# Performance work log

Hardware: AMD Instinct MI355X
Metric: run time of the kernel (lower is better)

## Reference

```python
"""Hybrid parallel-head-group backbone for a diffusion / flow-matching generator.

Two layers of one trunk. Each layer: adaLN-modulated RMSNorm -> ONE combined input
projection whose columns are split among three token mixers run in parallel on the same
normalised input:
  A) multi-head latent attention (low-rank q and kv compression, decoupled shared rotary key),
  B) grouped-query attention with per-head RMS-normalised q/k and 2-D axial rotary positions,
  C) Conformer convolution module (pointwise GLU -> depthwise conv width 31 -> LayerNorm -> swish -> pointwise),
each multiplied by its own SiLU gate path (Mamba-style widening), concatenated over head groups,
and mapped by ONE output projection; gated residual add. Context tokens are an un-noised prefix
that share all layer weights, are modulated by c_ctx, and read only context tokens; latent
queries attend in one softmax over all latent keys plus all context keys.

Inputs: x (BATCH, SEQ, D_MODEL), c (BATCH, D_MODEL), ctx (BATCH, CTX_LEN, D_MODEL), c_ctx (D_MODEL,),
plus per-layer parameters stacked on a leading DEPTH axis.
Output: latent stream (BATCH, SEQ, D_MODEL).
"""
import jax, jax.numpy as jnp
from jax import lax

D_MODEL = 1024
BATCH = 8
SEQ = 4096
DEPTH = 2

CTX_LEN = 256
GRID_W = 64
Q_BLOCK = 128
ROPE_THETA = 10000.0
EPS = 1e-6

MLA_HEADS = 6
MLA_Q_RANK = 256
MLA_KV_RANK = 128
MLA_NOPE = 64
MLA_ROPE = 32
MLA_V = 64
MLA_WIDTH = MLA_HEADS * MLA_V
GQA_HEADS = 6
GQA_KV_HEADS = 2
GQA_HEAD_DIM = 64
GQA_WIDTH = GQA_HEADS * GQA_HEAD_DIM
CONV_CH = 256
CONV_K = 31
MIX_WIDTH = MLA_WIDTH + GQA_WIDTH + CONV_CH

L_MLA_KV = 0
L_MLA_KR = L_MLA_KV + MLA_KV_RANK
L_GQA_K = L_MLA_KR + MLA_ROPE
L_GQA_V = L_GQA_K + GQA_KV_HEADS * GQA_HEAD_DIM
KV_COLS = L_GQA_V + GQA_KV_HEADS * GQA_HEAD_DIM
OFF_MLA_Q = 0
OFF_KV = OFF_MLA_Q + MLA_Q_RANK
OFF_GQA_Q = OFF_KV + KV_COLS
OFF_CONV = OFF_GQA_Q + GQA_WIDTH
OFF_GATE = OFF_CONV + 2 * CONV_CH
IN_COLS = OFF_GATE + MIX_WIDTH


def rms_norm(x, g):
    xf = x.astype(jnp.float32)
    y = xf * lax.rsqrt(jnp.mean(xf * xf, axis=-1, keepdims=True) + EPS)
    return (y * g.astype(jnp.float32)).astype(x.dtype)


def layer_norm(x, g, b):
    xf = x.astype(jnp.float32)
    mu = jnp.mean(xf, axis=-1, keepdims=True)
    var = jnp.mean(jnp.square(xf - mu), axis=-1, keepdims=True)
    y = (xf - mu) * lax.rsqrt(var + EPS) * g.astype(jnp.float32) + b.astype(jnp.float32)
    return y.astype(x.dtype)


def rope_1d(x, pos):
    half = x.shape[-1] // 2
    freqs = ROPE_THETA ** (-jnp.arange(half, dtype=jnp.float32) / half)
    ang = pos.astype(jnp.float32)[:, None] * freqs[None, :]
    cos = jnp.cos(ang)[None, :, None, :]
    sin = jnp.sin(ang)[None, :, None, :]
    xf = x.astype(jnp.float32)
    x1, x2 = xf[..., :half], xf[..., half:]
    return jnp.concatenate([x1 * cos - x2 * sin, x1 * sin + x2 * cos], axis=-1).astype(x.dtype)


def axial_rope(x, row, col):
    r = x.shape[-1] // 2
    return jnp.concatenate([rope_1d(x[..., :r], row), rope_1d(x[..., r:], col)], axis=-1)


def block_attention(q, k, v):
    """Bidirectional softmax attention swept over 128-query blocks.
    q (B,S,H,D), k (B,T,G,D), v (B,T,G,Dv) with H = G*R query heads per kv head.
    Returns (B, S, H*Dv)."""
    B, S, H, D = q.shape
    G = k.shape[2]
    R = H // G
    Dv = v.shape[-1]
    scale = D ** -0.5
    nblk = S // Q_BLOCK
    qb = q.reshape(B, nblk, Q_BLOCK, G, R, D).transpose(1, 0, 2, 3, 4, 5)

    def one_block(qi):
        s = jnp.einsum('bqgrd,bkgd->bgrqk', qi, k).astype(jnp.float32) * scale
        p = jax.nn.softmax(s, axis=-1).astype(v.dtype)
        return jnp.einsum('bgrqk,bkgv->bqgrv', p, v)

    o = lax.map(one_block, qb)
    return o.transpose(1, 0, 2, 3, 4, 5).reshape(B, S, H * Dv)


def mla_query(p, q_norm, w_uq, row, col):
    B, T = p.shape[:2]
    cq = rms_norm(p[..., OFF_MLA_Q:OFF_MLA_Q + MLA_Q_RANK], q_norm)
    q = (cq @ w_uq).reshape(B, T, MLA_HEADS, MLA_NOPE + MLA_ROPE)
    if row is not None:
        q = jnp.concatenate([q[..., :MLA_NOPE], axial_rope(q[..., MLA_NOPE:], row, col)], axis=-1)
    return q


def mla_keys_values(pkv, kv_norm, w_ukv, row, col):
    B, T = pkv.shape[:2]
    ckv = rms_norm(pkv[..., L_MLA_KV:L_MLA_KR], kv_norm)
    kv = (ckv @ w_ukv).reshape(B, T, MLA_HEADS, MLA_NOPE + MLA_V)
    k_nope, v = kv[..., :MLA_NOPE], kv[..., MLA_NOPE:]
    k_rope = pkv[..., L_MLA_KR:L_GQA_K][:, :, None, :]
    if row is not None:
        k_rope = axial_rope(k_rope, row, col)
    k_rope = jnp.broadcast_to(k_rope, (B, T, MLA_HEADS, MLA_ROPE))
    return jnp.concatenate([k_nope, k_rope], axis=-1), v


def gqa_query(p, q_norm, row, col):
    B, T = p.shape[:2]
    q = rms_norm(p[..., OFF_GQA_Q:OFF_CONV].reshape(B, T, GQA_HEADS, GQA_HEAD_DIM), q_norm)
    if row is not None:
        q = axial_rope(q, row, col)
    return q


def gqa_keys_values(pkv, k_norm, row, col):
    B, T = pkv.shape[:2]
    k = rms_norm(pkv[..., L_GQA_K:L_GQA_V].reshape(B, T, GQA_KV_HEADS, GQA_HEAD_DIM), k_norm)
    if row is not None:
        k = axial_rope(k, row, col)
    v = pkv[..., L_GQA_V:KV_COLS].reshape(B, T, GQA_KV_HEADS, GQA_HEAD_DIM)
    return k, v


def conformer_conv(u, dw_w, dw_b, ln_w, ln_b, pw_w, pw_b):
    a, g = jnp.split(u, 2, axis=-1)
    y = a * jax.nn.sigmoid(g)
    y = lax.conv_general_dilated(
        y, dw_w[:, None, :], window_strides=(1,),
        padding=((CONV_K // 2, CONV_K // 2),),
        dimension_numbers=('NWC', 'WIO', 'NWC'),
        feature_group_count=CONV_CH) + dw_b
    y = jax.nn.silu(layer_norm(y, ln_w, ln_b))
    return y @ pw_w + pw_b


def hybrid_layer(x, ctx, c, c_ctx, row, col, last,
                 norm_w, w_mod, b_mod, w_in, mla_q_norm, mla_w_uq, mla_kv_norm, mla_w_ukv,
                 gqa_q_norm, gqa_k_norm, conv_dw_w, conv_dw_b, conv_ln_w, conv_ln_b,
                 conv_pw_w, conv_pw_b, w_out):
    shift, scale, gate = jnp.split(jax.nn.silu(c) @ w_mod + b_mod, 3, axis=-1)
    shift_c, scale_c, gate_c = jnp.split(jax.nn.silu(c_ctx) @ w_mod + b_mod, 3, axis=-1)
    h = rms_norm(x, norm_w) * (1.0 + scale[:, None, :]) + shift[:, None, :]
    hc = rms_norm(ctx, norm_w) * (1.0 + scale_c) + shift_c

    p = h @ w_in
    if last:
        pc_kv = hc @ w_in[:, OFF_KV:OFF_GQA_Q]
    else:
        pc = hc @ w_in
        pc_kv = pc[..., OFF_KV:OFF_GQA_Q]
    p_kv = p[..., OFF_KV:OFF_GQA_Q]

    k_mla_c, v_mla_c = mla_keys_values(pc_kv, mla_kv_norm, mla_w_ukv, None, None)
    k_gqa_c, v_gqa_c = gqa_keys_values(pc_kv, gqa_k_norm, None, None)

    k_mla, v_mla = mla_keys_values(p_kv, mla_kv_norm, mla_w_ukv, row, col)
    q_mla = mla_query(p, mla_q_norm, mla_w_uq, row, col)
    o_mla = block_attention(q_mla, jnp.concatenate([k_mla, k_mla_c], axis=1),
                            jnp.concatenate([v_mla, v_mla_c], axis=1))
    k_gqa, v_gqa = gqa_keys_values(p_kv, gqa_k_norm, row, col)
    q_gqa = gqa_query(p, gqa_q_norm, row, col)
    o_gqa = block_attention(q_gqa, jnp.concatenate([k_gqa, k_gqa_c], axis=1),
                            jnp.concatenate([v_gqa, v_gqa_c], axis=1))
    o_conv = conformer_conv(p[..., OFF_CONV:OFF_GATE], conv_dw_w, conv_dw_b,
                            conv_ln_w, conv_ln_b, conv_pw_w, conv_pw_b)
    y = jnp.concatenate([o_mla, o_gqa, o_conv], axis=-1) * jax.nn.silu(p[..., OFF_GATE:])
    x_new = x + gate[:, None, :] * (y @ w_out)

    if last:
        return x_new, ctx

    oc_mla = block_attention(mla_query(pc, mla_q_norm, mla_w_uq, None, None), k_mla_c, v_mla_c)
    oc_gqa = block_attention(gqa_query(pc, gqa_q_norm, None, None), k_gqa_c, v_gqa_c)
    oc_conv = conformer_conv(pc[..., OFF_CONV:OFF_GATE], conv_dw_w, conv_dw_b,
                             conv_ln_w, conv_ln_b, conv_pw_w, conv_pw_b)
    yc = jnp.concatenate([oc_mla, oc_gqa, oc_conv], axis=-1) * jax.nn.silu(pc[..., OFF_GATE:])
    ctx_new = ctx + gate_c * (yc @ w_out)
    return x_new, ctx_new


def setup_inputs(seed: int = 0) -> dict:
    key = jax.random.key(seed)
    ks = jax.random.split(key, 24)
    f32 = jnp.float32
    nrm = lambda k, shape, s: jax.random.normal(k, shape, f32) * s
    L, D = DEPTH, D_MODEL
    return {
        'x': nrm(ks[0], (BATCH, SEQ, D), 1.0),
        'c': nrm(ks[1], (BATCH, D), 1.0),
        'ctx': nrm(ks[2], (BATCH, CTX_LEN, D), 1.0),
        'c_ctx': nrm(ks[3], (D,), 1.0),
        'norm_w': 1.0 + nrm(ks[4], (L, D), 0.05),
        'w_mod': nrm(ks[5], (L, D, 3 * D), 0.5 * D ** -0.5),
        'b_mod': nrm(ks[6], (L, 3 * D), 0.02),
        'w_in': nrm(ks[7], (L, D, IN_COLS), D ** -0.5),
        'mla_q_norm': 1.0 + nrm(ks[8], (L, MLA_Q_RANK), 0.05),
        'mla_w_uq': nrm(ks[9], (L, MLA_Q_RANK, MLA_HEADS * (MLA_NOPE + MLA_ROPE)), MLA_Q_RANK ** -0.5),
        'mla_kv_norm': 1.0 + nrm(ks[10], (L, MLA_KV_RANK), 0.05),
        'mla_w_ukv': nrm(ks[11], (L, MLA_KV_RANK, MLA_HEADS * (MLA_NOPE + MLA_V)), MLA_KV_RANK ** -0.5),
        'gqa_q_norm': 1.0 + nrm(ks[12], (L, GQA_HEAD_DIM), 0.05),
        'gqa_k_norm': 1.0 + nrm(ks[13], (L, GQA_HEAD_DIM), 0.05),
        'conv_dw_w': nrm(ks[14], (L, CONV_K, CONV_CH), CONV_K ** -0.5),
        'conv_dw_b': nrm(ks[15], (L, CONV_CH), 0.02),
        'conv_ln_w': 1.0 + nrm(ks[16], (L, CONV_CH), 0.05),
        'conv_ln_b': nrm(ks[17], (L, CONV_CH), 0.02),
        'conv_pw_w': nrm(ks[18], (L, CONV_CH, CONV_CH), CONV_CH ** -0.5),
        'conv_pw_b': nrm(ks[19], (L, CONV_CH), 0.02),
        'w_out': nrm(ks[20], (L, MIX_WIDTH, D), MIX_WIDTH ** -0.5),
        'final_norm_w': 1.0 + nrm(ks[21], (D,), 0.05),
    }


def reference(x, c, ctx, c_ctx, norm_w, w_mod, b_mod, w_in, mla_q_norm, mla_w_uq, mla_kv_norm,
              mla_w_ukv, gqa_q_norm, gqa_k_norm, conv_dw_w, conv_dw_b, conv_ln_w, conv_ln_b,
              conv_pw_w, conv_pw_b, w_out, final_norm_w):
    S = x.shape[1]
    rows = S // GRID_W
    row = jnp.repeat(jnp.arange(rows, dtype=jnp.int32), GRID_W)
    col = jnp.tile(jnp.arange(GRID_W, dtype=jnp.int32), rows)
    for l in range(DEPTH):
        x, ctx = hybrid_layer(
            x, ctx, c, c_ctx, row, col, l == DEPTH - 1,
            norm_w[l], w_mod[l], b_mod[l], w_in[l], mla_q_norm[l], mla_w_uq[l],
            mla_kv_norm[l], mla_w_ukv[l], gqa_q_norm[l], gqa_k_norm[l],
            conv_dw_w[l], conv_dw_b[l], conv_ln_w[l], conv_ln_b[l],
            conv_pw_w[l], conv_pw_b[l], w_out[l])
    return rms_norm(x, final_norm_w)
```

## Files before the change

kernel.hip:

```cpp
#include <hip/hip_runtime.h>
#include <hip/hip_cooperative_groups.h>
#include <cstdio>
#include <cstdint>
namespace cg = cooperative_groups;

#define DEVI __device__ __forceinline__
typedef unsigned short bfu;
typedef __attribute__((ext_vector_type(8))) short bf16x8;
typedef __attribute__((ext_vector_type(4))) short s16x4;
typedef __attribute__((ext_vector_type(16))) float f32x16;
typedef __attribute__((ext_vector_type(4))) float f32x4;
typedef __attribute__((ext_vector_type(4))) unsigned u32x4;
typedef __attribute__((ext_vector_type(2))) unsigned u32x2;

constexpr int NB = 8, SEQ = 4096, DM = 1024, CTX = 256, TK = SEQ + CTX;
constexpr int ML = NB * SEQ, MC = NB * CTX, MT = ML + MC;
constexpr int INC = 2592, INP = 2816;
constexpr int NTHR = 512;
constexpr float EPS = 1e-6f;
constexpr float LOG2E = 1.4426950408889634f;
constexpr float QS_M = 0.10206207261596575f * LOG2E;
constexpr float QS_G = 0.125f * LOG2E;
constexpr int PC_MLAQ = 0, PC_KV = 256, PC_KR = 384, PC_GK = 416, PC_GV = 544, PC_GQ = 672, PC_CONV = 1056, PC_GATE = 1568;

// ... 444 lines not shown
            float xn = x * rsqrtf(ss * (1.f / 64.f) + EPS) * gq;
            float pn = swz_xor<16>(xn);
            float o = firstg ? (xn * cs - pn * sn) : (pn * sn + xn * cs);
            Qg[((size_t)(b * 6 + h) * TK + t) * 64 + lane] = f2bf(o * QS_G);
          }
        }
#pragma unroll
        for (int g = 0; g < 2; ++g) {
          float x = bf2f(xk[q][g]);
          float ss = wsum(x * x);
          float xn = x * rsqrtf(ss * (1.f / 64.f) + EPS) * gk;
          float pn = swz_xor<16>(xn);
          float o = firstg ? (xn * cs - pn * sn) : (pn * sn + xn * cs);
          Kg[((size_t)(b * 2 + g) * TK + t) * 64 + lane] = f2bf(o);
          Vg[((size_t)(b * 2 + g) * TK + t) * 64 + lane] = xvv[q][g];
        }
        {
          const int e = lane & 31;
          float x = bf2f(xkr[q]);
          float pn = swz_xor<8>(x);
          float o = !(e & 8) ? (x * c2m[q] - pn * s2m[q]) : (pn * s2m[q] + x * c2m[q]);
          const bfu ob = f2bf(o);
          const int hb = lane >> 5;
#pragma unroll
          for (int hh = 0; hh < 3; ++hh) Km[((size_t)(b * 6 + hh * 2 + hb) * TK + t) * 96 + 64 + e] = ob;
        }
      }
    }
  }
  float* yb = reinterpret_cast<float*>(lds);
  float* ob = yb + 62 * 256;
  bfu* z = reinterpret_cast<bfu*>(P.ws + O_Z);
  const int ntl = NB * 128, ntc = last ? 0 : NB * 8;
  const int c = tid & 255, hf = tid >> 8;
  for (int tile = blockIdx.x; tile < ntl + ntc; tile += gridDim.x) {
    int rowbase, seqlen, t0;
    if (tile < ntl) { const int b = tile >> 7; rowbase = b * SEQ; seqlen = SEQ; t0 = (tile & 127) * 32; }
    else { const int tt = tile - ntl; const int b = tt >> 3; rowbase = ML + b * CTX; seqlen = CTX; t0 = (tt & 7) * 32; }
    __syncthreads();
    for (int idx = tid; idx < 62 * 32; idx += NTHR) {
      const int tr = idx >> 5, ch = idx & 31, tt = t0 - 15 + tr;
      f32x4 o0 = {0.f, 0.f, 0.f, 0.f}, o1 = {0.f, 0.f, 0.f, 0.f};
      if (tt >= 0 && tt < seqlen) {
        const bfu* pr = pbuf + (size_t)(rowbase + tt) * INC + PC_CONV + ch * 8;
        u32x4 a = *reinterpret_cast<const u32x4*>(pr), g = *reinterpret_cast<const u32x4*>(pr + 256);
#pragma unroll
        for (int j = 0; j < 4; ++j) {
          float al = bflo(a[j]), ah = bfhi(a[j]), gl = bflo(g[j]), gh = bfhi(g[j]);
          float yl = al * __builtin_amdgcn_rcpf(1.f + __expf(-gl)), yh = ah * __builtin_amdgcn_rcpf(1.f + __expf(-gh));
          if (j < 2) { o0[j * 2] = yl; o0[j * 2 + 1] = yh; } else { o1[(j - 2) * 2] = yl; o1[(j - 2) * 2 + 1] = yh; }
        }
      }
      *reinterpret_cast<f32x4*>(yb + tr * 256 + ch * 8) = o0;
      *reinterpret_cast<f32x4*>(yb + tr * 256 + ch * 8 + 4) = o1;
    }
    __syncthreads();
    {
      float acc[16];
      const float bias = P.conv_dw_b[layer * 256 + c];
#pragma unroll
      for (int i = 0; i < 16; ++i) acc[i] = bias;
      const float* wp = P.conv_dw_w + (size_t)layer * 31 * 256 + c;
      const float* yp = yb + (hf * 16) * 256 + c;
#pragma unroll
      for (int j = 0; j < 46; ++j) {
        const float yv = yp[j * 256];
#pragma unroll
        for (int i = 0; i < 16; ++i) {
          const int tap = j - i;
          if (tap >= 0 && tap < 31) acc[i] += wp[tap * 256] * yv;
        }
      }
#pragma unroll
      for (int i = 0; i < 16; ++i) ob[(hf * 16 + i) * 256 + c] = acc[i];
    }
    __syncthreads();
    {
      const f32x4 lw = *reinterpret_cast<const f32x4*>(P.conv_ln_w + layer * 256 + lane * 4);
      const f32x4 lb = *reinterpret_cast<const f32x4*>(P.conv_ln_b + layer * 256 + lane * 4);
#pragma unroll
      for (int q = 0; q < 4; ++q) {
        const int tok = wid * 4 + q;
        f32x4 v = *reinterpret_cast<const f32x4*>(ob + tok * 256 + lane * 4);
        const float mu = wsum(v[0] + v[1] + v[2] + v[3]) * (1.f / 256.f);
        const float d0 = v[0] - mu, d1 = v[1] - mu, d2 = v[2] - mu, d3 = v[3] - mu;
        const float var = wsum(d0 * d0 + d1 * d1 + d2 * d2 + d3 * d3) * (1.f / 256.f);
        const float rs = rsqrtf(var + EPS);
        const float n0 = siluf(d0 * rs * lw[0] + lb[0]), n1 = siluf(d1 * rs * lw[1] + lb[1]), n2 = siluf(d2 * rs * lw[2] + lb[2]), n3 = siluf(d3 * rs * lw[3] + lb[3]);
        u32x2 w = {pk2(n0, n1), pk2(n2, n3)};
        *reinterpret_cast<u32x2*>(z + (size_t)(rowbase + t0 + tok) * 256 + lane * 4) = w;
      }
    }
  }
  __syncthreads();
}

DEVI void phase_gemm_mid(int wv, const Params& P, int layer, bool last, char* lds) {
  const int tid = otid(wv);
  const bfu* pbuf = reinterpret_cast<const bfu*>(P.ws + O_P);
  const bfu* Wuq = reinterpret_cast<const bfu*>(P.ws + O_WUQ + layer * SZ_WUQ);
  const bfu* Wukv = reinterpret_cast<const bfu*>(P.ws + O_WUKV + layer * SZ_WUKV);
  const bfu* Wpw = reinterpret_cast<const bfu*>(P.ws + O_WPW + layer * SZ_WPW);
  const bfu* z = reinterpret_cast<const bfu*>(P.ws + O_Z);
  constexpr int PANELS = MT / 256, SUB = 13;
  int grp, loc, per, ngrp; blk_group(grp, loc, per, ngrp);
  const int PG = PANELS / ngrp, g0 = grp * PG;
  const NextTile none{nullptr, nullptr, 0, 0, 0, 0, false};
  for (int tl = loc; tl < PG * SUB; tl += per) {
    const int pm = g0 + tl / SUB, sub = tl % SUB, m0 = pm * 256;
    const bool ctxp = m0 >= ML;
    u32x4 ra[4], rb[2];
    if (sub < 5) { if (!(last && ctxp)) gemm_tile<EPI_Q, 2>(pbuf + PC_MLAQ, INC, Wuq, 256, 256, m0, sub * 128, lds, P, layer, tid, ra, rb, false, none); }
    else if (sub < 11) gemm_tile<EPI_KV, 2>(pbuf + PC_KV, INC, Wukv, 128, 128, m0, (sub - 5) * 128, lds, P, layer, tid, ra, rb, false, none);
    else { if (!(last && ctxp)) gemm_tile<EPI_CONV, 2>(z, 256, Wpw, 256, 256, m0, (sub - 11) * 128, lds, P, layer, tid, ra, rb, false, none); }
  }
}

DEVI int v_st(int k, int c) { return ((k >> 3) * 2 + (c >> 5)) * 512 + ((k & 7) * 32 + (c & 31)) * 2; }
DEVI int v_rd_base(int lane) { return ((lane & 3) << 3) | (((lane >> 2) & 3) << 6) | (((lane >> 4) & 1) << 5) | (((lane >> 5) & 1) << 8); }
constexpr int v_rd_off(int d0, int ks, int half) { return d0 * 512 + ks * 2048 + half * 1024; }
template <int OFF> DEVI s16x4 tr_read(int vb) {
  s16x4 r; asm volatile("ds_read_b64_tr_b16 %0, %1 offset:%2" : "=&v"(r) : "v"(vb), "i"(OFF) : "memory"); return r;
}
#define SBAR() __builtin_amdgcn_sched_barrier(0)

DEVI void pv_all(f32x16& oa, f32x16& ob, int vb, bf16x8 pa0, bf16x8 pa1, bf16x8 pa2, bf16x8 pa3) {
#define PK(L, H) (bf16x8){L[0], L[1], L[2], L[3], H[0], H[1], H[2], H[3]}
  const s16x4 a0 = tr_read<v_rd_off(0, 0, 0)>(vb), b0 = tr_read<v_rd_off(0, 0, 1)>(vb), c0 = tr_read<v_rd_off(1, 0, 0)>(vb), d0 = tr_read<v_rd_off(1, 0, 1)>(vb);
  const s16x4 a1 = tr_read<v_rd_off(0, 1, 0)>(vb), b1 = tr_read<v_rd_off(0, 1, 1)>(vb), c1 = tr_read<v_rd_off(1, 1, 0)>(vb), d1 = tr_read<v_rd_off(1, 1, 1)>(vb);
  const s16x4 a2 = tr_read<v_rd_off(0, 2, 0)>(vb), b2 = tr_read<v_rd_off(0, 2, 1)>(vb), c2 = tr_read<v_rd_off(1, 2, 0)>(vb), d2 = tr_read<v_rd_off(1, 2, 1)>(vb);
  const s16x4 a3 = tr_read<v_rd_off(0, 3, 0)>(vb), b3 = tr_read<v_rd_off(0, 3, 1)>(vb), c3 = tr_read<v_rd_off(1, 3, 0)>(vb), d3 = tr_read<v_rd_off(1, 3, 1)>(vb);
  asm volatile("s_waitcnt lgkmcnt(0)" ::: "memory"); SBAR();
  oa = mfma32(PK(a0, b0), pa0, oa); ob = mfma32(PK(c0, d0), pa0, ob);
  oa = mfma32(PK(a1, b1), pa1, oa); ob = mfma32(PK(c1, d1), pa1, ob);
  oa = mfma32(PK(a2, b2), pa2, oa); ob = mfma32(PK(c2, d2), pa2, ob);
  oa = mfma32(PK(a3, b3), pa3, oa); ob = mfma32(PK(c3, d3), pa3, ob);
#undef PK
}

template <bool FAST> DEVI void partialSM(f32x16& p0, f32x16& p1, float& m_reg, float& alpha) {
  if constexpr (FAST) { alpha = 1.f; return; }
  float pmax = p0[0];
#pragma unroll
  for (int r = 1; r < 16; ++r) pmax = fmaxf(pmax, p0[r]);
#pragma unroll
  for (int r = 0; r < 16; ++r) pmax = fmaxf(pmax, p1[r]);
  { auto rr = __builtin_amdgcn_permlane32_swap(__float_as_uint(pmax), __float_as_uint(pmax), false, false);
    pmax = fmaxf(__uint_as_float(rr[0]), __uint_as_float(rr[1])); }
  if (__all(pmax <= m_reg)) { alpha = 1.f; }
  else { const float mn = fmaxf(m_reg, pmax); alpha = __builtin_amdgcn_exp2f(m_reg - mn); m_reg = mn; }
#pragma unroll
  for (int r = 0; r < 16; ++r) p0[r] = __builtin_amdgcn_exp2f(p0[r] - m_reg);
#pragma unroll
  for (int r = 0; r < 16; ++r) p1[r] = p1[r] - m_reg;
}
template <bool FAST> DEVI void finishSM(f32x16& p0, f32x16& p1, float alpha, float& l_reg, bf16x8& pa0, bf16x8& pa1, bf16x8& pa2, bf16x8& pa3) {
  if constexpr (FAST) {
#pragma unroll
    for (int r = 0; r < 16; ++r) p0[r] = __builtin_amdgcn_exp2f(p0[r]);
  }
#pragma unroll
  for (int r = 0; r < 16; ++r) p1[r] = __builtin_amdgcn_exp2f(p1[r]);
  float ps = 0.f;
#pragma unroll
  for (int r = 0; r < 16; ++r) ps += p0[r];
#pragma unroll
  for (int r = 0; r < 16; ++r) ps += p1[r];
  if constexpr (FAST) { l_reg += ps; }
  else {
  { auto rr = __builtin_amdgcn_permlane32_swap(__float_as_uint(ps), __float_as_uint(ps), false, false);
    ps = __uint_as_float(rr[0]) + __uint_as_float(rr[1]); }
  l_reg = l_reg * alpha + ps;
  }
#define PK8(P, BASE, OUT) do { u32x4 w = {cvtpk(P[BASE + 0], P[BASE + 1]), cvtpk(P[BASE + 2], P[BASE + 3]), cvtpk(P[BASE + 4], P[BASE + 5]), cvtpk(P[BASE + 6], P[BASE + 7])}; \
    OUT = *reinterpret_cast<bf16x8*>(&w); } while (0)
  PK8(p0, 0, pa0); PK8(p0, 8, pa1); PK8(p1, 0, pa2); PK8(p1, 8, pa3);
#undef PK8
}

template <int DQK>
DEVI void qkt(f32x16& p0, f32x16& p1, const char* Ks, const bf16x8* qr, int r32, int hi) {
  constexpr int KROW = DQK * 2 + 16, ND = DQK / 16;
#pragma unroll
  for (int r = 0; r < 16; ++r) { p0[r] = 0.f; p1[r] = 0.f; }
  const char* ka = Ks + r32 * KROW + hi * 16;
  const char* kb = Ks + (32 + r32) * KROW + hi * 16;
  bf16x8 x0 = *reinterpret_cast<const bf16x8*>(ka), x1 = *reinterpret_cast<const bf16x8*>(kb), y0, y1;
#pragma unroll
  for (int d0 = 0; d0 < ND; d0 += 2) {
    if (d0 + 1 < ND) { y0 = *reinterpret_cast<const bf16x8*>(ka + (d0 + 1) * 32); y1 = *reinterpret_cast<const bf16x8*>(kb + (d0 + 1) * 32); }
    SBAR();
    p0 = mfma32(x0, qr[d0], p0); p1 = mfma32(x1, qr[d0], p1);
    SBAR();
    if (d0 + 1 < ND) {
      if (d0 + 2 < ND) { x0 = *reinterpret_cast<const bf16x8*>(ka + (d0 + 2) * 32); x1 = *reinterpret_cast<const bf16x8*>(kb + (d0 + 2) * 32); }
      SBAR();
      p0 = mfma32(y0, qr[d0 + 1], p0); p1 = mfma32(y1, qr[d0 + 1], p1);
      SBAR();
    }
  }
}

template <int DQK, bool FAST>
DEVI bool attn_unit(const bfu* __restrict__ Q, const bfu* __restrict__ Kh, const bfu* __restrict__ Vh, int nkeys,
                    const bfu* __restrict__ pg, bfu* __restrict__ yo, char* lds, int tid) {
  constexpr int KROW = DQK * 2 + 16, KT_BYTES = 64 * KROW, VT_BYTES = 8192, KCH = 64 * (DQK / 8);
  constexpr int CPR = DQK / 8;
  const int wid = tid >> 6, lane = tid & 63, r32 = lane & 31, hi = lane >> 5;
  char* K_lds = lds; char* V_lds = lds + 3 * KT_BYTES;
  float m_reg = -1e30f, l_reg = 0.f;
  f32x16 o0, o1;
#pragma unroll
  for (int r = 0; r < 16; ++r) { o0[r] = 0.f; o1[r] = 0.f; }
  bf16x8 qr[DQK / 16];
  {
    const bfu* Qw = Q + (size_t)(wid * 32 + r32) * DQK + hi * 8;
#pragma unroll
    for (int d0 = 0; d0 < DQK / 16; ++d0) qr[d0] = *reinterpret_cast<const bf16x8*>(Qw + d0 * 16);
  }
  const bool k2 = (tid + 512) < KCH;
  const int kq0 = tid, kq1 = tid + 512;
  const int kst0 = (kq0 / CPR) * KROW + (kq0 % CPR) * 16, kst1 = (kq1 / CPR) * KROW + (kq1 % CPR) * 16;
  const int vst = v_st(tid >> 3, (tid & 7) * 8);
  const int vb0 = (int)(uintptr_t)V_lds + v_rd_base(lane);
  u32x4 sk0, sk1, sv;
  sk1 = u32x4{0u, 0u, 0u, 0u};
#define SLOAD(kt) do { const bfu* kp_ = Kh + (size_t)(kt) * 64 * DQK; sk0 = *reinterpret_cast<const u32x4*>(kp_ + kq0 * 8); \
    if (k2) sk1 = *reinterpret_cast<const u32x4*>(kp_ + kq1 * 8); sv = *reinterpret_cast<const u32x4*>(Vh + (size_t)(kt) * 64 * 64 + tid * 8); } while (0)
#define SWRITE(s) do { *reinterpret_cast<u32x4*>(K_lds + (s) * KT_BYTES + kst0) = sk0; if (k2) *reinterpret_cast<u32x4*>(K_lds + (s) * KT_BYTES + kst1) = sk1; \
    *reinterpret_cast<u32x4*>(V_lds + (s) * VT_BYTES + vst) = sv; } while (0)
#define RESC(a) do { if constexpr (!FAST) if (__any((a) < 1.f)) { _Pragma("unroll") for (int r = 0; r < 16; ++r) { o0[r] *= (a); o1[r] *= (a); } } } while (0)
  f32x16 pA0, pA1, pB0, pB1; float alA, alB; bf16x8 pa0, pa1, pa2, pa3;
  const int NT = nkeys / 64;
  __syncthreads();
  SLOAD(0); SWRITE(0); SLOAD(1);
  __syncthreads();
  SWRITE(1); SLOAD(2);
  qkt<DQK>(pA0, pA1, K_lds, qr, r32, hi); partialSM<FAST>(pA0, pA1, m_reg, alA);
  __syncthreads();
  int sa = 0, sb = 1, sc = 2;
  for (int j = 1; j + 1 < NT; j += 2) {
    SWRITE(sc); if (j + 2 < NT) SLOAD(j + 2);
    SBAR(); qkt<DQK>(pB0, pB1, K_lds + sb * KT_BYTES, qr, r32, hi); if constexpr (FAST) SBAR();
    finishSM<FAST>(pA0, pA1, alA, l_reg, pa0, pa1, pa2, pa3); SBAR();
    pv_all(o0, o1, vb0 + sa * VT_BYTES, pa0, pa1, pa2, pa3);
    partialSM<FAST>(pB0, pB1, m_reg, alB); RESC(alB);
    __syncthreads();
    SWRITE(sa); if (j + 3 < NT) SLOAD(j + 3);
    SBAR(); qkt<DQK>(pA0, pA1, K_lds + sc * KT_BYTES, qr, r32, hi); if constexpr (FAST) SBAR();
    finishSM<FAST>(pB0, pB1, alB, l_reg, pa0, pa1, pa2, pa3); SBAR();
    pv_all(o0, o1, vb0 + sb * VT_BYTES, pa0, pa1, pa2, pa3);
    partialSM<FAST>(pA0, pA1, m_reg, alA); RESC(alA);
    __syncthreads();
    { const int t_ = sa; sa = sc; sc = sb; sb = t_; }
  }
  SBAR(); qkt<DQK>(pB0, pB1, K_lds + sb * KT_BYTES, qr, r32, hi);
  finishSM<FAST>(pA0, pA1, alA, l_reg, pa0, pa1, pa2, pa3); SBAR();
  pv_all(o0, o1, vb0 + sa * VT_BYTES, pa0, pa1, pa2, pa3);
  partialSM<FAST>(pB0, pB1, m_reg, alB); RESC(alB);
  finishSM<FAST>(pB0, pB1, alB, l_reg, pa0, pa1, pa2, pa3); SBAR();
  pv_all(o0, o1, vb0 + sb * VT_BYTES, pa0, pa1, pa2, pa3);
#undef SLOAD
#undef SWRITE
#undef RESC
  if constexpr (FAST) {
    { auto rr = __builtin_amdgcn_permlane32_swap(__float_as_uint(l_reg), __float_as_uint(l_reg), false, false);
      l_reg = __uint_as_float(rr[0]) + __uint_as_float(rr[1]); }
    const int bad = !(l_reg > 1e-30f && l_reg < 1e30f);
    const int wbad = __any(bad) ? 1 : 0;
    __syncthreads();
    if (lane == 0) reinterpret_cast<int*>(lds)[wid] = wbad;
    __syncthreads();
    int anyb = 0;
#pragma unroll
    for (int w = 0; w < NTHR / 64; ++w) anyb |= reinterpret_cast<const int*>(lds)[w];
    if (anyb) return false;
  }
  const float inv = 1.f / l_reg;
  const int qrow = wid * 32 + r32;
  const bfu* pgr = pg + (size_t)qrow * INC;
  bfu* yr = yo + (size_t)qrow * 1024;
#pragma unroll
  for (int g4 = 0; g4 < 4; ++g4) {
    const int cbase = 8 * g4 + 4 * hi;
    {
      u32x2 gw = *reinterpret_cast<const u32x2*>(pgr + cbase);
      float a0 = o0[g4 * 4 + 0] * inv * siluf(bflo(gw[0])), a1 = o0[g4 * 4 + 1] * inv * siluf(bfhi(gw[0]));
      float a2 = o0[g4 * 4 + 2] * inv * siluf(bflo(gw[1])), a3 = o0[g4 * 4 + 3] * inv * siluf(bfhi(gw[1]));
      u32x2 w = {pk2(a0, a1), pk2(a2, a3)};
      *reinterpret_cast<u32x2*>(yr + cbase) = w;
    }
    {
      u32x2 gw = *reinterpret_cast<const u32x2*>(pgr + 32 + cbase);
      float a0 = o1[g4 * 4 + 0] * inv * siluf(bflo(gw[0])), a1 = o1[g4 * 4 + 1] * inv * siluf(bfhi(gw[0]));
      float a2 = o1[g4 * 4 + 2] * inv * siluf(bflo(gw[1])), a3 = o1[g4 * 4 + 3] * inv * siluf(bfhi(gw[1]));
      u32x2 w = {pk2(a0, a1), pk2(a2, a3)};
      *reinterpret_cast<u32x2*>(yr + 32 + cbase) = w;
    }
  }
  return true;
}

template <int DQK>
DEVI bool attn_unit_ks(const bfu* __restrict__ Q, const bfu* __restrict__ Kh, const bfu* __restrict__ Vh, int nkeys,
                       const bfu* __restrict__ pg, bfu* __restrict__ yo, char* lds, int tid) {
  constexpr int KROW = DQK * 2 + 16, KT_BYTES = 64 * KROW, VT_BYTES = 8192, KCH = 64 * (DQK / 8), CPR = DQK / 8, ND = DQK / 16;
  const int wid = tid >> 6, lane = tid & 63, r32 = lane & 31, hi = lane >> 5;
  const int qg = wid >> 1, kh = wid & 1;
  char* K_lds = lds; char* V_lds = lds + 3 * KT_BYTES;
  float l0 = 0.f, l1 = 0.f;
  f32x16 o00, o01, o10, o11;
#pragma unroll
  for (int r = 0; r < 16; ++r) { o00[r] = 0.f; o01[r] = 0.f; o10[r] = 0.f; o11[r] = 0.f; }
  bf16x8 qa[ND], qb[ND];
  {
    const bfu* Qw = Q + (size_t)(qg * 64 + r32) * DQK + hi * 8;
#pragma unroll
    for (int d0 = 0; d0 < ND; ++d0) { qa[d0] = *reinterpret_cast<const bf16x8*>(Qw + d0 * 16); qb[d0] = *reinterpret_cast<const bf16x8*>(Qw + 32 * DQK + d0 * 16); }
  }
  const bool k2 = (tid + 512) < KCH;
  const int kq0 = tid, kq1 = tid + 512;
  const int kst0 = (kq0 / CPR) * KROW + (kq0 % CPR) * 16, kst1 = (kq1 / CPR) * KROW + (kq1 % CPR) * 16;
  const int vst = v_st(tid >> 3, (tid & 7) * 8);
  const int vb0 = (int)(uintptr_t)V_lds + kh * 4096 + v_rd_base(lane);
  const int kfo = (kh * 32 + r32) * KROW + hi * 16;
  u32x4 sk0, sk1, sv;
  sk1 = u32x4{0u, 0u, 0u, 0u};
  const unsigned ko0 = (unsigned)kq0 * 16u, ko1 = (unsigned)kq1 * 16u, vo0 = (unsigned)tid * 16u;
#define SLOAD(kt) do { const char* kp_ = reinterpret_cast<const char*>(Kh) + (size_t)(kt) * (64 * DQK * 2); sk0 = *reinterpret_cast<const u32x4*>(kp_ + ko0); \
    if (k2) sk1 = *reinterpret_cast<const u32x4*>(kp_ + ko1); sv = *reinterpret_cast<const u32x4*>(reinterpret_cast<const char*>(Vh) + (size_t)(kt) * (64 * 64 * 2) + vo0); } while (0)
#define SWRITE(s) do { *reinterpret_cast<u32x4*>(K_lds + (s) * KT_BYTES + kst0) = sk0; if (k2) *reinterpret_cast<u32x4*>(K_lds + (s) * KT_BYTES + kst1) = sk1; \
    *reinterpret_cast<u32x4*>(V_lds + (s) * VT_BYTES + vst) = sv; } while (0)
  const int NT = nkeys / 64;
  __syncthreads();
  SLOAD(0); SWRITE(0); SLOAD(1);
  __syncthreads();
  int slot = 0, wslot = 1;
  for (int j = 0; j < NT; ++j) {
    if (j + 1 < NT) SWRITE(wslot);
    if (j + 2 < NT) SLOAD(j + 2);
    f32x16 pA, pB;
#pragma unroll
    for (int r = 0; r < 16; ++r) { pA[r] = 0.f; pB[r] = 0.f; }
    {
      const char* kp = K_lds + slot * KT_BYTES + kfo;
#pragma unroll
      for (int d0 = 0; d0 < ND; ++d0) {
        const bf16x8 kx = *reinterpret_cast<const bf16x8*>(kp + d0 * 32);
        pA = mfma32(kx, qa[d0], pA); pB = mfma32(kx, qb[d0], pB);
      }
    }
    float psA = 0.f, psB = 0.f;
#pragma unroll
    for (int r = 0; r < 16; ++r) { pA[r] = __builtin_amdgcn_exp2f(pA[r]); pB[r] = __builtin_amdgcn_exp2f(pB[r]); }
#pragma unroll
    for (int r = 0; r < 16; ++r) { psA += pA[r]; psB += pB[r]; }
    l0 += psA; l1 += psB;
    bf16x8 fA0, fA1, fB0, fB1;
#define PK8(P, BASE, OUT) do { u32x4 w = {cvtpk(P[BASE + 0], P[BASE + 1]), cvtpk(P[BASE + 2], P[BASE + 3]), cvtpk(P[BASE + 4], P[BASE + 5]), cvtpk(P[BASE + 6], P[BASE + 7])}; \
    OUT = *reinterpret_cast<bf16x8*>(&w); } while (0)
    PK8(pA, 0, fA0); PK8(pA, 8, fA1); PK8(pB, 0, fB0); PK8(pB, 8, fB1);
#undef PK8
    SBAR();
    {
      const int vb = vb0 + slot * VT_BYTES;
#define PK(L, H) (bf16x8){L[0], L[1], L[2], L[3], H[0], H[1], H[2], H[3]}
      {
        const s16x4 a0 = tr_read<v_rd_off(0, 0, 0)>(vb), b0 = tr_read<v_rd_off(0, 0, 1)>(vb), c0 = tr_read<v_rd_off(1, 0, 0)>(vb), d0_ = tr_read<v_rd_off(1, 0, 1)>(vb);
        asm volatile("s_waitcnt lgkmcnt(0)" ::: "memory"); SBAR();
        const bf16x8 v00 = PK(a0, b0), v10 = PK(c0, d0_);
        o00 = mfma32(v00, fA0, o00); o01 = mfma32(v10, fA0, o01); o10 = mfma32(v00, fB0, o10); o11 = mfma32(v10, fB0, o11);
      }
      SBAR();
      {
        const s16x4 a1 = tr_read<v_rd_off(0, 1, 0)>(vb), b1 = tr_read<v_rd_off(0, 1, 1)>(vb), c1 = tr_read<v_rd_off(1, 1, 0)>(vb), d1_ = tr_read<v_rd_off(1, 1, 1)>(vb);
        asm volatile("s_waitcnt lgkmcnt(0)" ::: "memory"); SBAR();
        const bf16x8 v01 = PK(a1, b1), v11 = PK(c1, d1_);
        o00 = mfma32(v01, fA1, o00); o01 = mfma32(v11, fA1, o01); o10 = mfma32(v01, fB1, o10); o11 = mfma32(v11, fB1, o11);
      }
#undef PK
    }
    __syncthreads();
    slot = (slot == 2) ? 0 : slot + 1; wslot = (wslot == 2) ? 0 : wslot + 1;
  }
#undef SLOAD
#undef SWRITE
  float* cbuf = reinterpret_cast<float*>(lds);
  float* mine = cbuf + wid * (33 * 64) + lane;
  const float* theirs = cbuf + (wid ^ 1) * (33 * 64) + lane;
  f32x16 o0, o1; float l_reg;
  if (kh) {
#pragma unroll
    for (int r = 0; r < 16; ++r) { mine[r * 64] = o00[r]; mine[(16 + r) * 64] = o01[r]; }
    mine[32 * 64] = l0;
    o0 = o10; o1 = o11; l_reg = l1;
  } else {
#pragma unroll
    for (int r = 0; r < 16; ++r) { mine[r * 64] = o10[r]; mine[(16 + r) * 64] = o11[r]; }
    mine[32 * 64] = l1;
    o0 = o00; o1 = o01; l_reg = l0;
  }
  __syncthreads();
#pragma unroll
  for (int r = 0; r < 16; ++r) { o0[r] += theirs[r * 64]; o1[r] += theirs[(16 + r) * 64]; }
  l_reg += theirs[32 * 64];
  { auto rr = __builtin_amdgcn_permlane32_swap(__float_as_uint(l_reg), __float_as_uint(l_reg), false, false);
    l_reg = __uint_as_float(rr[0]) + __uint_as_float(rr[1]); }
  {
    const int bad = !(l_reg > 1e-30f && l_reg < 1e30f);
    const int wbad = __any(bad) ? 1 : 0;
    __syncthreads();
    if (lane == 0) reinterpret_cast<int*>(lds)[wid] = wbad;
    __syncthreads();
    int anyb = 0;
#pragma unroll
    for (int w = 0; w < NTHR / 64; ++w) anyb |= reinterpret_cast<const int*>(lds)[w];
    if (anyb) return false;
  }
  const float inv = 1.f / l_reg;
  const int qrow = qg * 64 + kh * 32 + r32;
  const bfu* pgr = pg + (size_t)qrow * INC;
  bfu* yr = yo + (size_t)qrow * 1024;
#pragma unroll
  for (int g4 = 0; g4 < 4; ++g4) {
    const int cbase = 8 * g4 + 4 * hi;
    {
      u32x2 gw = *reinterpret_cast<const u32x2*>(pgr + cbase);
      float a0 = o0[g4 * 4 + 0] * inv * siluf(bflo(gw[0])), a1 = o0[g4 * 4 + 1] * inv * siluf(bfhi(gw[0]));
      float a2 = o0[g4 * 4 + 2] * inv * siluf(bflo(gw[1])), a3 = o0[g4 * 4 + 3] * inv * siluf(bfhi(gw[1]));
      u32x2 w = {pk2(a0, a1), pk2(a2, a3)};
      *reinterpret_cast<u32x2*>(yr + cbase) = w;
    }
    {
      u32x2 gw = *reinterpret_cast<const u32x2*>(pgr + 32 + cbase);
      float a0 = o1[g4 * 4 + 0] * inv * siluf(bflo(gw[0])), a1 = o1[g4 * 4 + 1] * inv * siluf(bfhi(gw[0]));
      float a2 = o1[g4 * 4 + 2] * inv * siluf(bflo(gw[1])), a3 = o1[g4 * 4 + 3] * inv * siluf(bfhi(gw[1]));
      u32x2 w = {pk2(a0, a1), pk2(a2, a3)};
      *reinterpret_cast<u32x2*>(yr + 32 + cbase) = w;
    }
  }
  return true;
}

template <bool FAST> DEVI bool attn_dispatch(const Params& P, int b, int head12, int qb, bool ctxq, char* lds, int tid) {
  const bfu* pbuf = reinterpret_cast<const bfu*>(P.ws + O_P);
  bfu* yb = reinterpret_cast<bfu*>(P.ws + O_H);
  const int t0 = ctxq ? SEQ : qb * 256;
  const int row0 = ctxq ? ML + b * CTX : b * SEQ + qb * 256;
  const int kt0 = ctxq ? SEQ : 0, nkeys = ctxq ? CTX : TK;
  if (head12 < 6) {
    const int h = head12;
    const bfu* Q = reinterpret_cast<const bfu*>(P.ws + O_QM) + ((size_t)(b * 6 + h) * TK + t0) * 96;
    const bfu* K = reinterpret_cast<const bfu*>(P.ws + O_KM) + ((size_t)(b * 6 + h) * TK + kt0) * 96;
    const bfu* V = reinterpret_cast<const bfu*>(P.ws + O_VM) + ((size_t)(b * 6 + h) * TK + kt0) * 64;
    return attn_unit<96, FAST>(Q, K, V, nkeys, pbuf + (size_t)row0 * INC + PC_GATE + h * 64, yb + (size_t)row0 * 1024 + h * 64, lds, tid);
  } else {
    const int h = head12 - 6, g = h / 3;
    const bfu* Q = reinterpret_cast<const bfu*>(P.ws + O_QG) + ((size_t)(b * 6 + h) * TK + t0) * 64;
    const bfu* K = reinterpret_cast<const bfu*>(P.ws + O_KG) + ((size_t)(b * 2 + g) * TK + kt0) * 64;
    const bfu* V = reinterpret_cast<const bfu*>(P.ws + O_VG) + ((size_t)(b * 2 + g) * TK + kt0) * 64;
    return attn_unit<64, FAST>(Q, K, V, nkeys, pbuf + (size_t)row0 * INC + PC_GATE + 384 + h * 64, yb + (size_t)row0 * 1024 + 384 + h * 64, lds, tid);
  }
}

template <bool FAST> DEVI unsigned phase_attn(int wv, const Params& P, bool last, char* lds, unsigned mask) {
  const int tid = otid(wv);
  int grp, loc, per, ngrp; blk_group(grp, loc, per, ngrp);
  const int UL = (NB / ngrp) * 192, UC = last ? 0 : (NB / ngrp) * 12;
  unsigned bad = 0u; int k = 0;
  for (int u = loc; u < UL + UC; u += per, ++k) {
    if (!FAST && !((mask >> (k & 31)) & 1u)) continue;
    bool ok;
    if (u < UL) { const int ug = grp * UL + u; ok = attn_dispatch<FAST>(P, ug / 192, (ug % 192) >> 4, ug & 15, false, lds, tid); }
    else { const int ug = grp * UC + (u - UL); ok = attn_dispatch<FAST>(P, ug / 12, ug % 12, 0, true, lds, tid); }
    if (!ok) bad |= 1u << (k & 31);
  }
  return bad;
}

DEVI void phase_gemm_out(int wv, const Params& P, int layer, bool last, char* lds) {
  const int tid = otid(wv);
  const bfu* A = reinterpret_cast<const bfu*>(P.ws + O_H);
  const bfu* Bt = reinterpret_cast<const bfu*>(P.ws + O_WOUT + layer * SZ_WOUT);
  const int PANELS = last ? ML / 256 : MT / 256;
  constexpr int NT = 8;
  int grp, loc, per, ngrp; blk_group(grp, loc, per, ngrp);
  const int PG = PANELS / ngrp, g0 = grp * PG;
  u32x4 ra[4], rb[2]; bool pref = false;
  for (int tl = loc; tl < PG * NT; tl += per) {
    const int tn = tl + per;
    NextTile nx{A, Bt, 1024, 1024, (g0 + tn / NT) * 256, (tn % NT) * 128, tn < PG * NT};
    gemm_tile<EPI_OUT, 2>(A, 1024, Bt, 1024, 1024, (g0 + tl / NT) * 256, (tl % NT) * 128, lds, P, layer, tid, ra, rb, pref, nx);
    pref = nx.valid;
  }
}

DEVI void phase_final(int wv, const Params& P) {
  const int tid = otid(wv), wid = tid >> 6, lane = tid & 63;
  const int gw = blockIdx.x * (NTHR / 64) + wid, nw = gridDim.x * (NTHR / 64);
  const int b = gw & 7, i0 = gw >> 3, istep = nw >> 3;
  const size_t ro = (size_t)b * SEQ * 1024;
  float* xo = P.out + ro;
  const bfu* dsrc = reinterpret_cast<const bfu*>(P.ws + O_D) + ro;
  const float* g1v = reinterpret_cast<const float*>(P.ws + O_MOD) + (size_t)9 * 3072 + (size_t)b * 3072 + 2048;
  f32x4 GW[4], G1[4];
#pragma unroll
  for (int i = 0; i < 4; ++i) { GW[i] = *reinterpret_cast<const f32x4*>(P.final_norm_w + (i * 64 + lane) * 4); G1[i] = *reinterpret_cast<const f32x4*>(g1v + (i * 64 + lane) * 4); }
  f32x4 XA[2][4], XB[2][4]; u32x2 DA[2][4], DB[2][4];
#define LOADSET(X, D, IB) do { _Pragma("unroll") for (int q = 0; q < 2; ++q) { const int idx = (IB) + q * istep; if (idx < SEQ) { \
      _Pragma("unroll") for (int i = 0; i < 4; ++i) { X[q][i] = *reinterpret_cast<const f32x4*>(xo + (size_t)idx * 1024 + (i * 64 + lane) * 4); \
        D[q][i] = *reinterpret_cast<const u32x2*>(dsrc + (size_t)idx * 1024 + (i * 64 + lane) * 4); } } } } while (0)
#define PROCSET(X, D, IB) do { _Pragma("unroll") for (int q = 0; q < 2; ++q) { const int idx = (IB) + q * istep; if (idx < SEQ) { \
      float ss = 0.f; \
      _Pragma("unroll") for (int i = 0; i < 4; ++i) { \
        X[q][i][0] += G1[i][0] * bflo(D[q][i][0]); X[q][i][1] += G1[i][1] * bfhi(D[q][i][0]); \
        X[q][i][2] += G1[i][2] * bflo(D[q][i][1]); X[q][i][3] += G1[i][3] * bfhi(D[q][i][1]); \
        ss += X[q][i][0] * X[q][i][0] + X[q][i][1] * X[q][i][1] + X[q][i][2] * X[q][i][2] + X[q][i][3] * X[q][i][3]; } \
      ss = wsum(ss); \
      const float r = rsqrtf(ss * (1.f / 1024.f) + EPS); \
      _Pragma("unroll") for (int i = 0; i < 4; ++i) { \
        f32x4 o = {X[q][i][0] * r * GW[i][0], X[q][i][1] * r * GW[i][1], X[q][i][2] * r * GW[i][2], X[q][i][3] * r * GW[i][3]}; \
        *reinterpret_cast<f32x4*>(xo + (size_t)idx * 1024 + (i * 64 + lane) * 4) = o; } } } } while (0)
  int ib = i0;
  LOADSET(XA, DA, ib);
  while (ib < SEQ) {
    LOADSET(XB, DB, ib + 2 * istep);
    PROCSET(XA, DA, ib);
    ib += 2 * istep; if (ib >= SEQ) break;
    LOADSET(XA, DA, ib + 2 * istep);
    PROCSET(XB, DB, ib);
    ib += 2 * istep;
  }
#undef LOADSET
#undef PROCSET
}

DEVI bool is_t0(int wv) { return wv == 0 && __builtin_amdgcn_mbcnt_hi(~0u, __builtin_amdgcn_mbcnt_lo(~0u, 0u)) == 0u; }
#define XB_TMO      128
#define XB_XCNT(j)  (256  + 64 * (j))
#define XB_XSUB(j)  (1280 + 64 * (j))
#define XB_XGEN(j)  (2304 + 64 * (j))
#define XB_TOP      3328
#define XB_TOPGEN   3392
#define XB_SPIN_CAP (1u << 18)
#define LAS __attribute__((address_space(3)))
DEVI unsigned xb_ld(unsigned* p)              { return __hip_atomic_load(p, __ATOMIC_RELAXED, __HIP_MEMORY_SCOPE_AGENT); }
DEVI unsigned xb_add(unsigned* p, unsigned v) { return __hip_atomic_fetch_add(p, v, __ATOMIC_RELAXED, __HIP_MEMORY_SCOPE_AGENT); }
DEVI unsigned xb_xcc_id() { return (unsigned)__builtin_amdgcn_s_getreg((3 << 11) | 20) & 0xFu; }
#define XB_SPIN(cond, bar) do { unsigned _sp = 0; while (cond) { __builtin_amdgcn_s_sleep(1); \
    if ((++_sp & 255u) == 0u) { if (xb_ld(&(bar)[XB_TMO])) break; if (_sp > XB_SPIN_CAP) { atomicAdd(&(bar)[XB_TMO], 1u); break; } } } } while (0)
DEVI void xcd_barrier_complete(unsigned* bar, unsigned x, unsigned& nloc, unsigned& nx) {
  const unsigned G = gridDim.x * gridDim.y * gridDim.z;
  unsigned sum, cnt, mine, sp = 0u;
  for (;;) {
    sum = 0u; cnt = 0u; mine = 0u;
#pragma unroll
    for (unsigned j = 0; j < 16; ++j) { const unsigned c = xb_ld(&bar[XB_XCNT(j)]); sum += c; cnt += (c > 0u) ? 1u : 0u; mine = (j == x) ? c : mine; }
    if (sum == G) break;
    __builtin_amdgcn_s_sleep(1);
    if ((++sp & 255u) == 0u) { if (xb_ld(&bar[XB_TMO])) break; if (sp > XB_SPIN_CAP) { atomicAdd(&bar[XB_TMO], 1u); break; } }
  }
  nloc = mine > 0u ? mine : 1u; nx = cnt > 0u ? cnt : 1u;
}
DEVI void xcd_barrier(char* ws, char* lds, int wv) {
  asm volatile("s_waitcnt vmcnt(0)" ::: "memory");
  __syncthreads();
  if (is_t0(wv)) {
    unsigned* bar = reinterpret_cast<unsigned*>(ws + O_XBAR);
    volatile LAS unsigned* st = (volatile LAS unsigned*)(unsigned)((unsigned)(uintptr_t)lds + LDS_BYTES);
    const unsigned x = xb_xcc_id();
    __builtin_amdgcn_s_waitcnt(0);
    unsigned nloc = st[0], nx = st[1];
    if (nloc == 0u) { xcd_barrier_complete(bar, x, nloc, nx); st[0] = nloc; st[1] = nx; }
    const unsigned old = xb_add(&bar[XB_XSUB(x)], 1u);
    const unsigned gen = old / nloc;
    if (old + 1u == (gen + 1u) * nloc) {
      __builtin_amdgcn_fence(__ATOMIC_RELEASE, "agent");
      asm volatile("s_waitcnt vmcnt(0)" ::: "memory");
      const unsigned og = xb_add(&bar[XB_TOP], 1u);
      const unsigned tg = og / nx;
      if (og + 1u == (tg + 1u) * nx) xb_add(&bar[XB_TOPGEN], 1u);
      else XB_SPIN(xb_ld(&bar[XB_TOPGEN]) == tg, bar);
      __builtin_amdgcn_fence(__ATOMIC_ACQUIRE, "agent");
      xb_add(&bar[XB_XGEN(x)], 1u);
      asm volatile("s_waitcnt vmcnt(0)" ::: "memory");
    } else {
      XB_SPIN(xb_ld(&bar[XB_XGEN(x)]) == gen, bar);
      __builtin_amdgcn_fence(__ATOMIC_ACQUIRE, "agent");
      asm volatile("s_waitcnt vmcnt(0)" ::: "memory");
    }
  }
  __syncthreads();
}

DEVI void gsync(unsigned* ctr, unsigned gen, int wv) {
  asm volatile("s_waitcnt vmcnt(0)" ::: "memory");
  __syncthreads();
  if (is_t0(wv)) {
    __builtin_amdgcn_fence(__ATOMIC_RELEASE, "agent");
    asm volatile("s_waitcnt vmcnt(0)" ::: "memory");
    __hip_atomic_fetch_add(ctr, 1u, __ATOMIC_RELAXED, __HIP_MEMORY_SCOPE_AGENT);
    const unsigned target = gen * gridDim.x;
    while (__hip_atomic_load(ctr, __ATOMIC_RELAXED, __HIP_MEMORY_SCOPE_AGENT) < target) __builtin_amdgcn_s_sleep(1);
    __builtin_amdgcn_fence(__ATOMIC_ACQUIRE, "agent");
    asm volatile("s_waitcnt vmcnt(0)" ::: "memory");
  }
  __syncthreads();
}

#ifndef PH_MASK
#define PH_MASK 0xff
#endif
#ifndef REP_MASK
#define REP_MASK 0
#endif
__global__ void __launch_bounds__(NTHR) fwd_megakernel(Params P) {
  extern __shared__ __attribute__((aligned(16))) char lds[];
  cg::grid_group grid = cg::this_grid();
  const int wv = __builtin_amdgcn_readfirstlane((int)(threadIdx.x >> 6));
  {
    volatile LAS unsigned* xst = (volatile LAS unsigned*)(unsigned)((unsigned)(uintptr_t)lds + LDS_BYTES);
    if (threadIdx.x == 0) { xst[0] = 0u; xst[1] = 0u; (void)xb_add(reinterpret_cast<unsigned*>(P.ws + O_XBAR) + XB_XCNT(xb_xcc_id()), 1u); }
    __syncthreads();
  }
  if constexpr (PH_MASK & 1) phase_prep(wv, P, lds);
  grid.sync();
#pragma nounroll
  for (int layer = 0; layer < 2; ++layer) {
    const bool last = layer == 1;
    unsigned* bar = reinterpret_cast<unsigned*>(ows(P.ws + O_BAR));
    const unsigned g0 = layer * 6;
    if constexpr (PH_MASK & 2) phase_hnorm(wv, P, layer);
    if constexpr (PH_MASK & 1) { if (layer == 0) phase_wprep(wv, P); }
    xcd_barrier(P.ws, lds, wv);
    if constexpr (PH_MASK & 4) phase_gemm_in(wv, P, layer, last, lds);
    xcd_barrier(P.ws, lds, wv);
    if constexpr (PH_MASK & 8) phase_rows(wv, P, layer, last, lds);
    if constexpr (REP_MASK & 8) { __syncthreads(); phase_rows(wv, P, layer, last, lds); }
    xcd_barrier(P.ws, lds, wv);
    if constexpr (PH_MASK & 16) phase_gemm_mid(wv, P, layer, last, lds);
    if constexpr (REP_MASK & 16) { __syncthreads(); phase_gemm_mid(wv, P, layer, last, lds); }
    xcd_barrier(P.ws, lds, wv);
    unsigned badmask = 0u;
    if constexpr (PH_MASK & 32) badmask = phase_attn<true>(wv, P, last, lds, 0u);
    if (badmask && is_t0(wv)) __hip_atomic_fetch_add(bar + 16 + layer, 1u, __ATOMIC_RELAXED, __HIP_MEMORY_SCOPE_AGENT);
    xcd_barrier(P.ws, lds, wv);
    if (__hip_atomic_load(bar + 16 + layer, __ATOMIC_RELAXED, __HIP_MEMORY_SCOPE_AGENT) != 0u) {
      if constexpr (PH_MASK & 32) phase_attn<false>(wv, P, last, lds, badmask);
      xcd_barrier(P.ws, lds, wv);
    }
    if constexpr (PH_MASK & 64) phase_gemm_out(wv, P, layer, last, lds);
    if constexpr (REP_MASK & 64) { if (!last) { __syncthreads(); phase_gemm_out(wv, P, layer, last, lds); } }
    xcd_barrier(P.ws, lds, wv);
  }
  if constexpr (PH_MASK & 128) phase_final(wv, P);
}

extern "C" void kernel_launch(void* const* d_in, const int* in_sizes, int n_in, void* d_out, int out_size, void* d_ws, size_t ws_size, hipStream_t stream) {
  static int grid_blocks = 0;
  if (!grid_blocks) {
    int dev = 0, cus = 0, per_cu = 0;
    hipGetDevice(&dev);
    hipDeviceGetAttribute(&cus, hipDeviceAttributeMultiprocessorCount, dev);
    hipFuncSetAttribute((const void*)fwd_megakernel, hipFuncAttributeMaxDynamicSharedMemorySize, LDS_BYTES + 16);
    hipOccupancyMaxActiveBlocksPerMultiprocessor(&per_cu, fwd_megakernel, NTHR, LDS_BYTES + 16);
    if (per_cu < 1) { fprintf(stderr, "kernel_launch: occupancy query returned %d\n", per_cu); per_cu = 1; }
    grid_blocks = cus;
    if (ws_size < O_END) fprintf(stderr, "kernel_launch: workspace too small: %zu < %zu\n", ws_size, (size_t)O_END);
  }
  Params p{};
  const float** f = reinterpret_cast<const float**>(&p);
  for (int i = 0; i < 22; ++i) f[i] = static_cast<const float*>(d_in[i]);
  p.out = static_cast<float*>(d_out);
  p.ws = static_cast<char*>(d_ws);
  hipMemsetAsync(p.ws + O_BAR, 0, 256 + 3456 * 4, stream);
  void* args[] = {&p};
  hipError_t e = hipLaunchCooperativeKernel((const void*)fwd_megakernel, dim3(grid_blocks), dim3(NTHR), args, LDS_BYTES + 16, stream);
  if (e != hipSuccess) fprintf(stderr, "cooperative launch failed: %s (grid %d)\n", hipGetErrorString(e), grid_blocks);
}
```

Measured before the change: 2.390 ms.

## Add 128-key-tile attention unit for MLA heads in fast path

Adds a new attention kernel variant that processes 128 keys per tile with double-buffered K/V staging in LDS, one 32-row query slice per wave, and a fixed-max softmax (no running max rescale). The FAST path for the MLA heads now uses it instead of the 64-key-tile unit. The aim is fewer barriers and loop iterations per key and more work per LDS stage. It needs more LDS and registers, which may lower occupancy. The non-finite-sum check falls back to the slow path if the fixed-max softmax overflows.

New measurement: 2.389 ms. No clear change (-0.0%).

```diff
diff --git a/kernel.hip b/kernel.hip
--- a/kernel.hip
+++ b/kernel.hip
@@ -770,6 +770,93 @@
 }
 
 template <int DQK>
+DEVI bool attn_unit_w128(const bfu* __restrict__ Q, const bfu* __restrict__ Kh, const bfu* __restrict__ Vh, int nkeys,
+                         const bfu* __restrict__ pg, bfu* __restrict__ yo, char* lds, int tid) {
+  constexpr int KROW = DQK * 2 + 16, KT_BYTES = 128 * KROW, VT_BYTES = 16384, CPR = DQK / 8, NKC = 128 * CPR / NTHR;
+  const int wid = tid >> 6, lane = tid & 63, r32 = lane & 31, hi = lane >> 5;
+  char* K_lds = lds; char* V_lds = lds + 2 * KT_BYTES;
+  float l_reg = 0.f;
+  f32x16 o0, o1;
+#pragma unroll
+  for (int r = 0; r < 16; ++r) { o0[r] = 0.f; o1[r] = 0.f; }
+  bf16x8 qr[DQK / 16];
+  {
+    const bfu* Qw = Q + (size_t)(wid * 32 + r32) * DQK + hi * 8;
+#pragma unroll
+    for (int d0 = 0; d0 < DQK / 16; ++d0) qr[d0] = *reinterpret_cast<const bf16x8*>(Qw + d0 * 16);
+  }
+  int kst[NKC];
+#pragma unroll
+  for (int i = 0; i < NKC; ++i) { const int q_ = tid + i * NTHR; kst[i] = (q_ / CPR) * KROW + (q_ % CPR) * 16; }
+  const int vst0 = v_st(tid >> 3, (tid & 7) * 8), vst1 = v_st(64 + (tid >> 3), (tid & 7) * 8);
+  const int vb0 = (int)(uintptr_t)V_lds + v_rd_base(lane);
+  u32x4 sk[NKC], sv0, sv1;
+#define SLOAD(kt) do { const bfu* kp_ = Kh + (size_t)(kt) * 128 * DQK + tid * 8; _Pragma("unroll") for (int i = 0; i < NKC; ++i) sk[i] = *reinterpret_cast<const u32x4*>(kp_ + i * NTHR * 8); \
+    const bfu* vp_ = Vh + (size_t)(kt) * 128 * 64 + tid * 8; sv0 = *reinterpret_cast<const u32x4*>(vp_); sv1 = *reinterpret_cast<const u32x4*>(vp_ + NTHR * 8); } while (0)
+#define SWRITE(s) do { _Pragma("unroll") for (int i = 0; i < NKC; ++i) *reinterpret_cast<u32x4*>(K_lds + (s) * KT_BYTES + kst[i]) = sk[i]; \
+    *reinterpret_cast<u32x4*>(V_lds + (s) * VT_BYTES + vst0) = sv0; *reinterpret_cast<u32x4*>(V_lds + (s) * VT_BYTES + vst1) = sv1; } while (0)
+  const int NT = nkeys / 128;
+  float m_dummy = 0.f, al_dummy = 1.f;
+  __syncthreads();
+  SLOAD(0); SWRITE(0);
+  if (1 < NT) SLOAD(1);
+  __syncthreads();
+  for (int j = 0; j < NT; ++j) {
+    const int sl = j & 1;
+    if (j + 1 < NT) SWRITE(sl ^ 1);
+    if (j + 2 < NT) SLOAD(j + 2);
+    f32x16 p0, p1, p2, p3; bf16x8 pa0, pa1, pa2, pa3, pb0, pb1, pb2, pb3;
+    qkt<DQK>(p0, p1, K_lds + sl * KT_BYTES, qr, r32, hi);
+    qkt<DQK>(p2, p3, K_lds + sl * KT_BYTES + 64 * KROW, qr, r32, hi);
+    finishSM<true>(p0, p1, al_dummy, l_reg, pa0, pa1, pa2, pa3);
+    finishSM<true>(p2, p3, al_dummy, l_reg, pb0, pb1, pb2, pb3);
+    SBAR();
+    pv_all(o0, o1, vb0 + sl * VT_BYTES, pa0, pa1, pa2, pa3);
+    pv_all(o0, o1, vb0 + sl * VT_BYTES + 8192, pb0, pb1, pb2, pb3);
+    __syncthreads();
+  }
+#undef SLOAD
+#undef SWRITE
+  (void)m_dummy;
+  { auto rr = __builtin_amdgcn_permlane32_swap(__float_as_uint(l_reg), __float_as_uint(l_reg), false, false);
+    l_reg = __uint_as_float(rr[0]) + __uint_as_float(rr[1]); }
+  {
+    const int bad = !(l_reg > 1e-30f && l_reg < 1e30f);
+    const int wbad = __any(bad) ? 1 : 0;
+    __syncthreads();
+    if (lane == 0) reinterpret_cast<int*>(lds)[wid] = wbad;
+    __syncthreads();
+    int anyb = 0;
+#pragma unroll
+    for (int w = 0; w < NTHR / 64; ++w) anyb |= reinterpret_cast<const int*>(lds)[w];
+    if (anyb) return false;
+  }
+  const float inv = 1.f / l_reg;
+  const int qrow = wid * 32 + r32;
+  const bfu* pgr = pg + (size_t)qrow * INC;
+  bfu* yr = yo + (size_t)qrow * 1024;
+#pragma unroll
+  for (int g4 = 0; g4 < 4; ++g4) {
+    const int cbase = 8 * g4 + 4 * hi;
+    {
+      u32x2 gw = *reinterpret_cast<const u32x2*>(pgr + cbase);
+      float a0 = o0[g4 * 4 + 0] * inv * siluf(bflo(gw[0])), a1 = o0[g4 * 4 + 1] * inv * siluf(bfhi(gw[0]));
+      float a2 = o0[g4 * 4 + 2] * inv * siluf(bflo(gw[1])), a3 = o0[g4 * 4 + 3] * inv * siluf(bfhi(gw[1]));
+      u32x2 w = {pk2(a0, a1), pk2(a2, a3)};
+      *reinterpret_cast<u32x2*>(yr + cbase) = w;
+    }
+    {
+      u32x2 gw = *reinterpret_cast<const u32x2*>(pgr + 32 + cbase);
+      float a0 = o1[g4 * 4 + 0] * inv * siluf(bflo(gw[0])), a1 = o1[g4 * 4 + 1] * inv * siluf(bfhi(gw[0]));
+      float a2 = o1[g4 * 4 + 2] * inv * siluf(bflo(gw[1])), a3 = o1[g4 * 4 + 3] * inv * siluf(bfhi(gw[1]));
+      u32x2 w = {pk2(a0, a1), pk2(a2, a3)};
+      *reinterpret_cast<u32x2*>(yr + 32 + cbase) = w;
+    }
+  }
+  return true;
+}
+
+template <int DQK>
 DEVI bool attn_unit_ks(const bfu* __restrict__ Q, const bfu* __restrict__ Kh, const bfu* __restrict__ Vh, int nkeys,
                        const bfu* __restrict__ pg, bfu* __restrict__ yo, char* lds, int tid) {
   constexpr int KROW = DQK * 2 + 16, KT_BYTES = 64 * KROW, VT_BYTES = 8192, KCH = 64 * (DQK / 8), CPR = DQK / 8, ND = DQK / 16;
@@ -921,7 +1008,8 @@
     const bfu* Q = reinterpret_cast<const bfu*>(P.ws + O_QM) + ((size_t)(b * 6 + h) * TK + t0) * 96;
     const bfu* K = reinterpret_cast<const bfu*>(P.ws + O_KM) + ((size_t)(b * 6 + h) * TK + kt0) * 96;
     const bfu* V = reinterpret_cast<const bfu*>(P.ws + O_VM) + ((size_t)(b * 6 + h) * TK + kt0) * 64;
-    return attn_unit<96, FAST>(Q, K, V, nkeys, pbuf + (size_t)row0 * INC + PC_GATE + h * 64, yb + (size_t)row0 * 1024 + h * 64, lds, tid);
+    if constexpr (FAST) return attn_unit_w128<96>(Q, K, V, nkeys, pbuf + (size_t)row0 * INC + PC_GATE + h * 64, yb + (size_t)row0 * 1024 + h * 64, lds, tid);
+    else return attn_unit<96, false>(Q, K, V, nkeys, pbuf + (size_t)row0 * INC + PC_GATE + h * 64, yb + (size_t)row0 * 1024 + h * 64, lds, tid);
   } else {
     const int h = head12 - 6, g = h / 3;
     const bfu* Q = reinterpret_cast<const bfu*>(P.ws + O_QG) + ((size_t)(b * 6 + h) * TK + t0) * 64;
```
